# Performance work log

Hardware: AMD Instinct MI355X
Metric: run time of the kernel (lower is better)

Reference implementation:

```python
"""Hybrid bidirectional encoder block (1 layer) with parallel gated token mixers and a PEER channel mixer.

Per layer l:
  h    = RMSNorm(x)
  proj = h @ W_in            single combined projection, columns partitioned into
                             [HGRN2 q | HGRN2 i | HGRN2 f_fwd | HGRN2 f_bwd | HGRN2 out-gate |
                              conv B | conv C | conv h | memory-attn q | 3 merge gates]
  A: bidirectional HGRN2 (4 heads, state 128x128, chunkwise), group RMSNorm, swish output gate
  B: short gated conv  y = B * conv3(C * h), centred depthwise width-3
  M: 4-head cross-attention into 256 memory tokens (mem)
  each branch projected to D_MODEL, merged with per-channel sigmoid gates, one output projection
  x    = x + W_out(sum_n sigmoid(g_n) * W_n(branch_n))
  x    = x + PEER(RMSNorm(x))   8 heads, product keys 128x128 -> 16384 single-neuron experts
  y    = RMSNorm_final(x)
Inputs: x (BATCH, SEQ, D_MODEL), mem (BATCH, 256, D_MODEL), per-layer weights.
Output: (BATCH, SEQ, D_MODEL).
"""
import jax, jax.numpy as jnp
from jax import lax

D_MODEL = 1024
BATCH = 16
SEQ = 2048
DEPTH = 1

EPS = 1e-6
N_MEM = 256
BRANCH_WIDTH = 512
N_BRANCH = 3
HG_HEADS = 4
HG_DK = 128
HG_DV = 128
HG_WIDTH = HG_HEADS * HG_DV
HG_CHUNK = 64
SC_WIDTH = BRANCH_WIDTH
SC_KERNEL = 3
MX_HEADS = 4
MX_HD = 128
MX_WIDTH = MX_HEADS * MX_HD
IN_SPLITS = tuple(BRANCH_WIDTH * i for i in range(1, 10))
IN_COLS = 9 * BRANCH_WIDTH + N_BRANCH * D_MODEL
PEER_HEADS = 8
PEER_NKEYS = 128
PEER_N = PEER_NKEYS * PEER_NKEYS
PEER_DQ = 256
PEER_TOPK = 16
PEER_TOKEN_BLOCK = 128


def rms_norm(x, g):
    xf = x.astype(jnp.float32)
    y = xf * lax.rsqrt(jnp.mean(xf * xf, axis=-1, keepdims=True) + EPS)
    return (y * g.astype(jnp.float32)).astype(x.dtype)


def hgrn2_chunk_scan(q, k, v, log_f):
    """Forward-direction HGRN2 recurrence in chunkwise form (float32).
    S_t = diag(f_t) S_{t-1} + k_t v_t^T,  o_t = S_t^T q_t.
    q, k, log_f: (B, S, H, DK); v: (B, S, H, DV) -> (B, S, H, DV)."""
    B, S, H, _ = q.shape
    C = HG_CHUNK
    n = S // C
    to_chunks = lambda t: t.reshape(B, n, C, H, t.shape[-1]).transpose(0, 3, 1, 2, 4)
    q, k, v, log_f = map(to_chunks, (q, k, v, log_f))
    G = jnp.cumsum(log_f, axis=3)
    G_ref = G[:, :, :, C // 2 - 1:C // 2, :]
    q_r = q * jnp.exp(G - G_ref)
    k_r = k * jnp.exp(G_ref - G)
    scores = jnp.einsum('bhncd,bhnsd->bhncs', q_r, k_r)
    mask = jnp.tril(jnp.ones((C, C), dtype=bool))
    intra = jnp.einsum('bhncs,bhnse->bhnce', jnp.where(mask, scores, 0.0), v)
    G_last = G[:, :, :, -1:, :]
    dS = jnp.einsum('bhncd,bhnce->bhnde', k * jnp.exp(G_last - G), v)
    decay = jnp.exp(G_last[:, :, :, 0, :])

    def step(S_prev, inp):
        dS_c, dec_c = inp
        return dec_c[..., None] * S_prev + dS_c, S_prev

    S0 = jnp.zeros((B, H, q.shape[-1], v.shape[-1]), jnp.float32)
    _, S_start = lax.scan(step, S0, (jnp.moveaxis(dS, 2, 0), jnp.moveaxis(decay, 2, 0)))
    S_start = jnp.moveaxis(S_start, 0, 2)
    inter = jnp.einsum('bhncd,bhnde->bhnce', q * jnp.exp(G), S_start)
    o = intra + inter
    return o.transpose(0, 2, 3, 1, 4).reshape(B, S, H, v.shape[-1])


def hgrn2_direction(q, v, z, lb, reverse):
    """One scan direction with its own forget-gate logits z and lower bound lb."""
    B, S = z.shape[:2]
    zf = z.astype(jnp.float32)
    log_f = jnp.log(lb + (1.0 - lb) * jax.nn.sigmoid(zf))
    k = (1.0 - lb) * jax.nn.sigmoid(-zf)
    heads = lambda t: t.reshape(B, S, HG_HEADS, HG_DK)
    args = (heads(q), heads(k), v.reshape(B, S, HG_HEADS, HG_DV), heads(log_f))
    if reverse:
        args = tuple(jnp.flip(t, axis=1) for t in args)
    o = hgrn2_chunk_scan(*args)
    return jnp.flip(o, axis=1) if reverse else o


def token_mixers(h, mem, w_in, lb, hg_norm_g, sc_conv_w, mem_norm_g, w_mem_kv, w_branch, w_out):
    B, S, _ = h.shape
    proj = h @ w_in
    hq, hi, hf_fwd, hf_bwd, hg, sb, sc, sh, mq, gates = jnp.split(proj, IN_SPLITS, axis=-1)

    q = jax.nn.silu(hq.astype(jnp.float32))
    v = hi.astype(jnp.float32)
    o = hgrn2_direction(q, v, hf_fwd, lb[0], False) + hgrn2_direction(q, v, hf_bwd, lb[1], True)
    o = o * lax.rsqrt(jnp.mean(o * o, axis=-1, keepdims=True) + EPS)
    y_hg = (o.reshape(B, S, HG_WIDTH) * hg_norm_g.astype(jnp.float32)
            * jax.nn.silu(hg.astype(jnp.float32))).astype(h.dtype)

    u = sc * sh
    conv = lax.conv_general_dilated(u, sc_conv_w[:, None, :], window_strides=(1,), padding='SAME',
                                    dimension_numbers=('NWC', 'WIO', 'NWC'),
                                    feature_group_count=SC_WIDTH)
    y_sc = sb * conv

    m = rms_norm(mem, mem_norm_g)
    mk, mv = jnp.split(m @ w_mem_kv, 2, axis=-1)
    qh = mq.reshape(B, S, MX_HEADS, MX_HD)
    kh = mk.reshape(B, N_MEM, MX_HEADS, MX_HD)
    vh = mv.reshape(B, N_MEM, MX_HEADS, MX_HD)
    logits = jnp.einsum('bshd,bmhd->bhsm', qh, kh).astype(jnp.float32) * (MX_HD ** -0.5)
    p = jax.nn.softmax(logits, axis=-1).astype(h.dtype)
    y_mx = jnp.einsum('bhsm,bmhd->bshd', p, vh).reshape(B, S, MX_WIDTH)

    branches = jnp.stack([y_hg, y_sc, y_mx], axis=2)
    projected = jnp.einsum('bsnc,ncd->bsnd', branches, w_branch)
    gate = jax.nn.sigmoid(gates.reshape(B, S, N_BRANCH, D_MODEL))
    merged = jnp.sum(gate * projected, axis=2)
    return merged @ w_out


def peer(h, w_q, sub_keys, u, v):
    """Product-key retrieval over PEER_N single-neuron experts."""
    B, S, D = h.shape
    T = B * S
    hf = h.reshape(T, D)
    q = (hf @ w_q).reshape(T, PEER_HEADS, 2, PEER_DQ // 2).astype(jnp.float32)
    s = jnp.einsum('thpd,hpkd->thpk', q, sub_keys.astype(jnp.float32))
    top_s, top_i = lax.top_k(s, PEER_TOPK)
    cand_s = (top_s[:, :, 0, :, None] + top_s[:, :, 1, None, :]).reshape(T, PEER_HEADS, -1)
    cand_i = (top_i[:, :, 0, :, None] * PEER_NKEYS + top_i[:, :, 1, None, :]).reshape(T, PEER_HEADS, -1)
    best_s, best_pos = lax.top_k(cand_s, PEER_TOPK)
    expert_idx = jnp.take_along_axis(cand_i, best_pos, axis=-1)
    gate = jax.nn.softmax(best_s, axis=-1).astype(h.dtype)

    nb = T // PEER_TOKEN_BLOCK

    def block(args):
        xb, idxb, gb = args
        ub = jnp.take(u, idxb, axis=0)
        act = jax.nn.gelu(jnp.einsum('td,thkd->thk', xb, ub), approximate=False)
        vb = jnp.take(v, idxb, axis=0)
        return jnp.einsum('thk,thkd->td', gb * act, vb)

    out = lax.map(block, (hf.reshape(nb, PEER_TOKEN_BLOCK, D),
                          expert_idx.reshape(nb, PEER_TOKEN_BLOCK, PEER_HEADS, PEER_TOPK),
                          gate.reshape(nb, PEER_TOKEN_BLOCK, PEER_HEADS, PEER_TOPK)))
    return out.reshape(B, S, D)


def setup_inputs(seed: int = 0) -> dict:
    key = jax.random.key(seed)
    ks = jax.random.split(key, 20)
    f32 = jnp.float32
    nrm = lambda k, shape, scale: jax.random.normal(k, shape, f32) * scale
    gain = lambda k, shape: 1.0 + 0.05 * jax.random.normal(k, shape, f32)
    return {
        "x": nrm(ks[0], (BATCH, SEQ, D_MODEL), 1.0),
        "mem": nrm(ks[1], (BATCH, N_MEM, D_MODEL), 1.0),
        "norm_mix_g": gain(ks[2], (DEPTH, D_MODEL)),
        "w_in": nrm(ks[3], (DEPTH, D_MODEL, IN_COLS), D_MODEL ** -0.5),
        "hg_lb": nrm(ks[4], (DEPTH + 1, 2, HG_WIDTH), 0.1),
        "hg_norm_g": gain(ks[5], (DEPTH, HG_WIDTH)),
        "sc_conv_w": nrm(ks[6], (DEPTH, SC_KERNEL, SC_WIDTH), SC_KERNEL ** -0.5),
        "mem_norm_g": gain(ks[7], (DEPTH, D_MODEL)),
        "w_mem_kv": nrm(ks[8], (DEPTH, D_MODEL, 2 * MX_WIDTH), D_MODEL ** -0.5),
        "w_branch": nrm(ks[9], (DEPTH, N_BRANCH, BRANCH_WIDTH, D_MODEL), BRANCH_WIDTH ** -0.5),
        "w_out": nrm(ks[10], (DEPTH, D_MODEL, D_MODEL), D_MODEL ** -0.5),
        "norm_ffn_g": gain(ks[11], (DEPTH, D_MODEL)),
        "peer_w_q": nrm(ks[12], (DEPTH, D_MODEL, PEER_HEADS * PEER_DQ), D_MODEL ** -0.5),
        "peer_sub_keys": nrm(ks[13], (DEPTH, PEER_HEADS, 2, PEER_NKEYS, PEER_DQ // 2), (PEER_DQ // 2) ** -0.5),
        "peer_u": nrm(ks[14], (DEPTH, PEER_N, D_MODEL), D_MODEL ** -0.5),
        "peer_v": nrm(ks[15], (DEPTH, PEER_N, D_MODEL), D_MODEL ** -0.5),
        "final_norm_g": gain(ks[16], (D_MODEL,)),
    }


def reference(x, mem, norm_mix_g, w_in, hg_lb, hg_norm_g, sc_conv_w, mem_norm_g, w_mem_kv,
              w_branch, w_out, norm_ffn_g, peer_w_q, peer_sub_keys, peer_u, peer_v, final_norm_g):
    lb_table = jnp.cumsum(jax.nn.softmax(hg_lb.astype(jnp.float32), axis=0), axis=0)
    for l in range(DEPTH):
        h = rms_norm(x, norm_mix_g[l])
        x = x + token_mixers(h, mem, w_in[l], lb_table[l], hg_norm_g[l], sc_conv_w[l],
                             mem_norm_g[l], w_mem_kv[l], w_branch[l], w_out[l])
        h = rms_norm(x, norm_ffn_g[l])
        x = x + peer(h, peer_w_q[l], peer_sub_keys[l], peer_u[l], peer_v[l])
    return rms_norm(x, final_norm_g)
```

## Files before the change

### kernel.hip

```cpp
#include <hip/hip_runtime.h>
#include <cstdio>
#include <cstdint>

#ifndef MK_N_LAUNCHES
#define MK_N_LAUNCHES 1
#endif

#define LAS __attribute__((address_space(3)))
#define GAS __attribute__((address_space(1)))
typedef unsigned short bf16;
typedef short bf16x8 __attribute__((ext_vector_type(8)));
typedef short s16x4 __attribute__((ext_vector_type(4)));
typedef short v4i16_t __attribute__((ext_vector_type(4)));
typedef float f32x2 __attribute__((ext_vector_type(2)));
typedef float f32x4 __attribute__((ext_vector_type(4)));
typedef float f32x16 __attribute__((ext_vector_type(16)));
typedef unsigned u32x2 __attribute__((ext_vector_type(2)));
typedef unsigned u32x4 __attribute__((ext_vector_type(4)));
typedef __bf16 bf16x2_t __attribute__((ext_vector_type(2)));
typedef GAS unsigned gu32;
#define RLX_AGENT __ATOMIC_RELAXED, __HIP_MEMORY_SCOPE_AGENT
#define DI __device__ __forceinline__

constexpr int D_MODEL = 1024, BATCH = 16, SEQ = 2048, T_ALL = BATCH * SEQ;
// ... 641 lines not shown
#pragma unroll
    for (int k = 0; k < 8; ++k) hw[k] = *(const unsigned*)(proj + (size_t)(8 * w + k) * PC + C_HG + h * 128 + 2 * lane);
    __syncthreads();
    LAS float* O = (LAS float*)(lds + O_OFF);
#pragma unroll
    for (int i = 0; i < 16; ++i) O[(32 * ct + crow(i, hh)) * OS + 32 * et + r] = o[i];
    __syncthreads();
    const f32x2 gn = *(const f32x2*)(F.hg_norm_g + h * 128 + 2 * lane);
    bf16* yhg = (bf16*)(F.ws + WS_YHG);
    const int a16 = (lane ^ 16) << 2, a32 = (lane ^ 32) << 2;
#pragma unroll
    for (int k = 0; k < 8; ++k) { const int c = 8 * w + k; const f32x2 v = *(const LAS f32x2*)(O + c * OS + 2 * lane);
        float ss = row_sum16(v.x * v.x + v.y * v.y); ss += bperm_f(a16, ss); ss += bperm_f(a32, ss);
        const float rstd = __builtin_amdgcn_rsqf(ss * (1.0f / 128.0f) + EPS);
        const float z0 = bflo(hw[k]), z1 = bfhi(hw[k]);
        const float y0 = v.x * rstd * gn.x * (z0 * fast_sig(z0)), y1 = v.y * rstd * gn.y * (z1 * fast_sig(z1));
        *(unsigned*)(yhg + (row0 + c) * 512 + h * 128 + 2 * lane) = cvtpk(y0, y1); }
    __syncthreads();
}

DI void attn_item(Frame& F, int g, int item) {
    F.refresh();
    constexpr int KS = 272, VS = 528, K_OFF = 0, V_OFF = 69632;
    LAS unsigned char* lds = F.lds;
    const int qb = item & 7, h = (item >> 3) & 3, b = item >> 5, bglob = g * BG + b;
    const bf16* Km = (const bf16*)(F.ws + WS_KMEM) + (size_t)bglob * 256 * 512 + h * 128;
    const bf16* VT = (const bf16*)(F.ws + WS_VT) + (size_t)(h * 128) * 4096 + bglob * 256;
    const int tid = F.tid;
#pragma unroll
    for (int i = 0; i < 8; ++i) { const int id = tid + 512 * i, key = id >> 4, ch = id & 15;
        *(LAS u32x4*)(lds + K_OFF + key * KS + ch * 16) = *(const u32x4*)(Km + (size_t)key * 512 + ch * 8); }
#pragma unroll
    for (int i = 0; i < 8; ++i) { const int id = tid + 512 * i, e = id >> 5, ch = id & 31;
        *(LAS u32x4*)(lds + V_OFF + e * VS + ch * 16) = *(const u32x4*)(VT + (size_t)e * 4096 + ch * 8); }
    __syncthreads();
    const int w = F.wave, lane = F.lane, r = lane & 31, hh = lane >> 5;
    const size_t qrow0 = (size_t)b * SEQ + qb * 256 + w * 32;
    const bf16* proj = (const bf16*)(F.ws + WS_PROJ);
    bf16x8 qf[8];
#pragma unroll
    for (int ks = 0; ks < 8; ++ks) qf[ks] = *(const bf16x8*)(proj + (qrow0 + r) * PC + C_MQ + h * 128 + 16 * ks + 8 * hh);
    const float scale = 0.08838834764831845f;
    float m_run = -INFINITY, l_run = 0.f;
#pragma unroll 1
    for (int kt = 0; kt < 8; ++kt) {
        f32x16 X;
#pragma unroll
        for (int i = 0; i < 16; ++i) X[i] = 0.f;
#pragma unroll
        for (int ks = 0; ks < 8; ++ks) { const bf16x8 a = *(const LAS bf16x8*)(lds + K_OFF + (32 * kt + r) * KS + (16 * ks + 8 * hh) * 2); X = MFMA32(a, qf[ks], X); }
        float tm = X[0];
#pragma unroll
        for (int i = 1; i < 16; ++i) tm = fmaxf(tm, X[i]);
        tm *= scale;
        const float mn = fmaxf(m_run, tm); float ls = 0.f;
#pragma unroll
        for (int i = 0; i < 16; ++i) ls += __expf(X[i] * scale - mn);
        l_run = l_run * __expf(m_run - mn) + ls; m_run = mn;
    }
    { const float mo = __shfl_xor(m_run, 32), lo = __shfl_xor(l_run, 32); const float m = fmaxf(m_run, mo);
      l_run = l_run * __expf(m_run - m) + lo * __expf(mo - m); m_run = m; }
    const float inv_l = 1.0f / l_run;
    f32x16 O[4];
#pragma unroll
    for (int e = 0; e < 4; ++e)
#pragma unroll
        for (int i = 0; i < 16; ++i) O[e][i] = 0.f;
#pragma unroll 1
    for (int kt = 0; kt < 8; ++kt) {
        f32x16 X;
#pragma unroll
        for (int i = 0; i < 16; ++i) X[i] = 0.f;
#pragma unroll
        for (int ks = 0; ks < 8; ++ks) { const bf16x8 a = *(const LAS bf16x8*)(lds + K_OFF + (32 * kt + r) * KS + (16 * ks + 8 * hh) * 2); X = MFMA32(a, qf[ks], X); }
#pragma unroll
        for (int i = 0; i < 16; ++i) X[i] = __expf(X[i] * scale - m_run) * inv_l;
#pragma unroll
        for (int s2 = 0; s2 < 2; ++s2) { const bf16x8 xs = pack8(X, s2);
#pragma unroll
            for (int e = 0; e < 4; ++e) { const LAS unsigned char* vp = lds + V_OFF + (32 * e + r) * VS + (32 * kt + 16 * s2 + 4 * hh) * 2;
                const bf16x8 pb = cat8(*(const LAS s16x4*)vp, *(const LAS s16x4*)(vp + 16));
                O[e] = MFMA32(xs, pb, O[e]); } }
    }
    bf16* ymx = (bf16*)(F.ws + WS_YMX);
#pragma unroll
    for (int e = 0; e < 4; ++e)
#pragma unroll
        for (int i = 0; i < 16; ++i) ymx[(qrow0 + crow(i, hh)) * 512 + h * 128 + 32 * e + r] = (bf16)f2bf(O[e][i]);
    __syncthreads();
}

DI void conv_phase(Frame& F) {
    F.refresh();
    const bf16* proj = (const bf16*)(F.ws + WS_PROJ); bf16* ysc = (bf16*)(F.ws + WS_YSC); const float* cw = F.sc_conv_w;
    const int gt = F.vcu * 512 + F.tid, NGT = F.G * 512;
    for (int id = gt; id < TG * 64; id += NGT) {
        const int c8 = id & 63, t = id >> 6, ts = t & (SEQ - 1);
        const bf16* pr = proj + (size_t)t * PC + c8 * 8;
        const u32x4 z4 = (u32x4){0u, 0u, 0u, 0u};
        const u32x4 sb = *(const u32x4*)(pr + C_SB), c1 = *(const u32x4*)(pr + C_SC), h1 = *(const u32x4*)(pr + C_SH);
        const u32x4 c0 = ts > 0 ? *(const u32x4*)(pr - PC + C_SC) : z4, h0 = ts > 0 ? *(const u32x4*)(pr - PC + C_SH) : z4;
        const u32x4 c2 = ts < SEQ - 1 ? *(const u32x4*)(pr + PC + C_SC) : z4, h2 = ts < SEQ - 1 ? *(const u32x4*)(pr + PC + C_SH) : z4;
        const f32x4 wa0 = *(const f32x4*)(cw + c8 * 8), wa1 = *(const f32x4*)(cw + c8 * 8 + 4), wb0 = *(const f32x4*)(cw + 512 + c8 * 8), wb1 = *(const f32x4*)(cw + 512 + c8 * 8 + 4),
                    wc0 = *(const f32x4*)(cw + 1024 + c8 * 8), wc1 = *(const f32x4*)(cw + 1024 + c8 * 8 + 4);
        float y[8];
#pragma unroll
        for (int k = 0; k < 4; ++k) {
            const float w0l = k < 2 ? wa0[2 * k] : wa1[2 * k - 4], w0h = k < 2 ? wa0[2 * k + 1] : wa1[2 * k - 3];
            const float w1l = k < 2 ? wb0[2 * k] : wb1[2 * k - 4], w1h = k < 2 ? wb0[2 * k + 1] : wb1[2 * k - 3];
            const float w2l = k < 2 ? wc0[2 * k] : wc1[2 * k - 4], w2h = k < 2 ? wc0[2 * k + 1] : wc1[2 * k - 3];
            y[2 * k]     = bflo(sb[k]) * (w0l * (bflo(c0[k]) * bflo(h0[k])) + w1l * (bflo(c1[k]) * bflo(h1[k])) + w2l * (bflo(c2[k]) * bflo(h2[k])));
            y[2 * k + 1] = bfhi(sb[k]) * (w0h * (bfhi(c0[k]) * bfhi(h0[k])) + w1h * (bfhi(c1[k]) * bfhi(h1[k])) + w2h * (bfhi(c2[k]) * bfhi(h2[k]))); }
        u32x4 o; o.x = cvtpk(y[0], y[1]); o.y = cvtpk(y[2], y[3]); o.z = cvtpk(y[4], y[5]); o.w = cvtpk(y[6], y[7]);
        *(u32x4*)(ysc + (size_t)t * 512 + c8 * 8) = o;
    }
}

DI unsigned ord_key(float v, int idx) { unsigned u = __builtin_bit_cast(unsigned, v); u ^= (u >> 31) ? 0xFFFFFFFFu : 0x80000000u; return (u & 0xFFFFFF80u) | (unsigned)(127 - idx); }
DI float key_val(unsigned k) { unsigned u = k & 0xFFFFFF80u; u = (u & 0x80000000u) ? (u ^ 0x80000000u) : ~u; return __builtin_bit_cast(float, u); }
DI float dot2bf(unsigned a, unsigned b, float c) { return __builtin_amdgcn_fdot2_f32_bf16(__builtin_bit_cast(bf16x2_t, a), __builtin_bit_cast(bf16x2_t, b), c, false); }
DI float dot8(const u32x4& a, const u32x4& b, float c) { c = dot2bf(a.x, b.x, c); c = dot2bf(a.y, b.y, c); c = dot2bf(a.z, b.z, c); return dot2bf(a.w, b.w, c); }
__host__ __device__ constexpr int cand_off(int i) { return i == 0 ? 0 : i == 1 ? 16 : i == 2 ? 24 : i == 3 ? 29 : i == 4 ? 33 : i == 5 ? 36 : i == 6 ? 38 : i == 7 ? 40 : 34 + i; }
__host__ __device__ constexpr int cand_i(int c) { return c < 16 ? 0 : c < 24 ? 1 : c < 29 ? 2 : c < 33 ? 3 : c < 36 ? 4 : c < 38 ? 5 : c < 40 ? 6 : c < 42 ? 7 : c - 34; }
__host__ __device__ constexpr int cand_pos(int c) { return cand_i(c) * 16 + (c - cand_off(cand_i(c))); }

#define PEER_CE(i, j) do { const unsigned hi_ = max(k[i], k[j]), lo_ = min(k[i], k[j]); k[i] = hi_; k[j] = lo_; } while (0)
DI void peer_topk_first(const float* srow, LAS float* ssc, LAS int* six, int lane) {
    const int gq = lane >> 4, li = lane & 15;
    const float* sl = srow + (gq >> 1) * 256 + (gq & 1) * 128 + li * 8;
    f32x4 nva = *(const f32x4*)sl, nvb = *(const f32x4*)(sl + 4);
#pragma unroll 1
    for (int hp = 0; hp < 4; ++hp) {
        const f32x4 va = nva, vb = nvb;
        if (hp < 3) { nva = *(const f32x4*)(sl + 512 * (hp + 1)); nvb = *(const f32x4*)(sl + 512 * (hp + 1) + 4); }
        unsigned k[8];
        k[0] = ord_key(va.x, li * 8 + 0); k[1] = ord_key(va.y, li * 8 + 1); k[2] = ord_key(va.z, li * 8 + 2); k[3] = ord_key(va.w, li * 8 + 3);
        k[4] = ord_key(vb.x, li * 8 + 4); k[5] = ord_key(vb.y, li * 8 + 5); k[6] = ord_key(vb.z, li * 8 + 6); k[7] = ord_key(vb.w, li * 8 + 7);
        PEER_CE(0, 1); PEER_CE(2, 3); PEER_CE(4, 5); PEER_CE(6, 7); PEER_CE(0, 2); PEER_CE(1, 3); PEER_CE(4, 6); PEER_CE(5, 7); PEER_CE(1, 2); PEER_CE(5, 6);
        PEER_CE(0, 4); PEER_CE(1, 5); PEER_CE(2, 6); PEER_CE(3, 7); PEER_CE(2, 4); PEER_CE(3, 5); PEER_CE(1, 2); PEER_CE(3, 4); PEER_CE(5, 6);
        unsigned mine = 0u;
#pragma unroll
        for (int rd = 0; rd < 16; ++rd) {
            const unsigned m = row_max16(k[0]);
            mine = (li == rd) ? m : mine;
            const bool wn = (k[0] == m);
            k[0] = wn ? k[1] : k[0]; k[1] = wn ? k[2] : k[1]; k[2] = wn ? k[3] : k[2]; k[3] = wn ? k[4] : k[3];
            k[4] = wn ? k[5] : k[4]; k[5] = wn ? k[6] : k[5]; k[6] = wn ? k[7] : k[6]; k[7] = wn ? 0u : k[7];
        }
        const int o = ((2 * hp + (gq >> 1)) * 2 + (gq & 1)) * 16 + li;
        ssc[o] = key_val(mine); six[o] = 127 - (int)(mine & 127u);
    }
}
DI void peer_topk_second(const LAS float* ssc, const LAS int* six, LAS int* widx, LAS float* wgate, int lane, int emask, int hd_lo, int hd_hi) {
    const int ci = cand_i(lane), cj = lane - cand_off(ci); const bool cvalid = lane < 50;
    const int a16 = (lane ^ 16) << 2, a32 = (lane ^ 32) << 2;
#pragma unroll 2
    for (int hd = hd_lo; hd < hd_hi; ++hd) {
        const float a = ssc[(hd * 2) * 16 + ci], bq = ssc[(hd * 2 + 1) * 16 + cj];
        const int ia = six[(hd * 2) * 16 + ci], ib = six[(hd * 2 + 1) * 16 + cj];
        const float cs = a + bq;
        unsigned ck = __builtin_bit_cast(unsigned, cs); ck ^= (ck >> 31) ? 0xFFFFFFFFu : 0x80000000u; ck = cvalid ? ((ck & ~63u) | (unsigned)(63 - lane)) : 0u;
        int rank = 0;
#pragma unroll
        for (int c2 = 0; c2 < 50; ++c2) { const unsigned k2 = (unsigned)__builtin_amdgcn_readlane((int)ck, c2); rank += (int)(k2 > ck); }
        const bool sel = cvalid && rank < 16;
        const float mx = __builtin_bit_cast(float, __builtin_amdgcn_readlane(__builtin_bit_cast(int, cs), 0));
        const float ev = sel ? __builtin_amdgcn_exp2f((cs - mx) * 1.4426950408889634f) : 0.f;
        float sum = row_sum16(ev); sum += bperm_f(a16, sum); sum += bperm_f(a32, sum);
        if (sel) { widx[hd * 16 + rank] = ((ia * 128 + ib) & emask) * 512  ; wgate[hd * 16 + rank] = ev * __builtin_amdgcn_rcpf(sum); }
    }
}
#undef PEER_CE

constexpr float PEER_QSTEP = 0.35f;
constexpr float PEER_U_SCALE = 32.0f / PEER_QSTEP;
constexpr float PEER_UF4_SCALE = 64.0f;
constexpr float PEER_H4_SCALE = 2.0f;
#ifndef PROBE_SKIP
#define PROBE_SKIP 0
#endif
#define PSKIP(b) ((PROBE_SKIP >> (b)) & 1 && dry)
#ifndef PROBE_NODMA
#define PROBE_NODMA 0
#endif
#ifndef PROBE_EMASK
#define PROBE_EMASK 16383
#endif
#ifndef PEER_VARIANT
#define PEER_VARIANT 0
#endif
#ifndef PEER_R
#define PEER_R 16
#endif
#if PEER_R == 32
#define PEER_RM4 28
#elif PEER_R == 16
#define PEER_RM4 12
#elif PEER_R == 64
#define PEER_RM4 60
#endif
constexpr int PEER_NPROD = 2, PEER_NCONS = 8 - PEER_NPROD, PEER_CPP = PEER_NCONS / PEER_NPROD;
constexpr int PEER_NQ = 2 * PEER_NCONS;
#ifndef PEER_HP
#define PEER_HP 5
#endif
constexpr int PEER_SLOT_BYTES = 3072;
constexpr int PEER_FLAG_OFF = PEER_NQ * PEER_SLOT_BYTES, PEER_PRIV_OFF = PEER_FLAG_OFF + 64, PEER_PRIV_BYTES = 2560, PEER_RING_OFF = 53248;
static_assert(PEER_PRIV_OFF + PEER_NCONS * PEER_PRIV_BYTES <= PEER_RING_OFF && PEER_RING_OFF + PEER_NCONS * PEER_R * 1024 <= MISC_OFF && PEER_R <= 64 && (PEER_R & (PEER_R - 1)) == 0 && PEER_NCONS % PEER_NPROD == 0, "PEER LDS map");
DI void glds16(const void* gsrc, unsigned lds_dst) { unsigned keep;
    asm volatile("s_mov_b32 %0, m0\n\ts_mov_b32 m0, %2\n\ts_nop 0\n\tglobal_load_lds_dwordx4 %1, off\n\ts_mov_b32 m0, %0" : "=&s"(keep) : "v"(gsrc), "s"(lds_dst) : "memory"); }
DI void glds16s(const void* sbase, unsigned voff, unsigned lds_dst) { unsigned keep;
    asm volatile("s_mov_b32 %0, m0\n\ts_mov_b32 m0, %3\n\ts_nop 0\n\tglobal_load_lds_dwordx4 %1, %2\n\ts_mov_b32 m0, %0" : "=&s"(keep) : "v"(voff), "s"(sbase), "s"(lds_dst) : "memory"); }
DI void glds16s_x4(const void* sbase, unsigned v0, unsigned v1, unsigned v2, unsigned v3, unsigned lds_dst) { unsigned keep;
    asm volatile("s_mov_b32 %0, m0\n\ts_mov_b32 m0, %6\n\ts_nop 0\n\tglobal_load_lds_dwordx4 %1, %5\n\tglobal_load_lds_dwordx4 %2, %5 offset:1024\n\tglobal_load_lds_dwordx4 %3, %5 offset:2048\n\tglobal_load_lds_dwordx4 %4, %5 offset:3072\n\ts_mov_b32 m0, %0"
                 : "=&s"(keep) : "v"(v0), "v"(v1), "v"(v2), "v"(v3), "s"(sbase), "s"(lds_dst) : "memory"); }
#define PEER_STR2(x) #x
#define PEER_STR(x) PEER_STR2(x)
typedef int i32x4 __attribute__((ext_vector_type(4)));
typedef int i32x8 __attribute__((ext_vector_type(8)));
DI void peer_phase(Frame& F, int tg, bool dry) {
    F.refresh();
    __syncthreads();
    const int lane = F.lane, wv = F.wave;
    volatile LAS unsigned* flags = (volatile LAS unsigned*)(F.lds + PEER_FLAG_OFF);
    if (F.tid <= PEER_NQ) flags[F.tid] = 0u;
    __syncthreads();
    const int NPG = F.G * PEER_NPROD;
    if (wv < PEER_NPROD) {
        const int pg = F.vcu * PEER_NPROD + wv;
        int i = 0;
        for (int tl = pg; tl < TG; tl += NPG, ++i) {
            float tch0 = 0.f;
            if (tl + NPG < TG) tch0 = ((const float*)(F.ws + WS_S) + (size_t)(tl + NPG) * 2048)[lane * 32];
            const int q = PEER_NPROD * i + wv, slot = q % PEER_NQ;
            LAS float* ssc = (LAS float*)(F.lds + slot * PEER_SLOT_BYTES); LAS int* six = (LAS int*)(F.lds + slot * PEER_SLOT_BYTES + 1024);
            while (flags[slot] != 0u) __builtin_amdgcn_s_sleep(2);
            asm volatile("" ::: "memory");
            if (!PSKIP(0)) peer_topk_first((const float*)(F.ws + WS_S) + (size_t)tl * 2048, ssc, six, lane);
            if (PEER_HP > 0 && !PSKIP(1)) peer_topk_second(ssc, six, (LAS int*)(F.lds + slot * PEER_SLOT_BYTES + 2048), (LAS float*)(F.lds + slot * PEER_SLOT_BYTES + 2560), lane, dry ? PROBE_EMASK : 16383, 0, PEER_HP);
            asm volatile("s_waitcnt lgkmcnt(0)" :: "v"(tch0) : "memory");
            if (lane == 0) flags[slot] = (unsigned)q + 1u;
        }
    } else {
        const unsigned char* Ub = F.ws + WS_U; const unsigned char* Vb = F.ws + WS_V; const unsigned lo16 = 16u * (unsigned)(lane & 31);
        const int a16 = (lane ^ 16) << 2, a32 = (lane ^ 32) << 2; const int grp = lane >> 4;
        const int cidx = wv - PEER_NPROD;
        LAS int* sidx = (LAS int*)(F.lds + PEER_PRIV_OFF + cidx * PEER_PRIV_BYTES); LAS float* sgate = (LAS float*)(F.lds + PEER_PRIV_OFF + cidx * PEER_PRIV_BYTES + 512);
        LAS unsigned char* ring = F.lds + PEER_RING_OFF + cidx * (PEER_R * 1024);
        const unsigned ringb = (unsigned)(uintptr_t)ring;
        LAS unsigned char* hrow = F.lds + PEER_PRIV_OFF + cidx * PEER_PRIV_BYTES + 1536;
        unsigned usw[4];
#pragma unroll
        for (int q = 0; q < 4; ++q) usw[q] = 16u * (unsigned)((lane & 31) ^ (2 * q + (lane >> 5))) + (4096u - 1024u * q);
        const LAS unsigned char* uadr[4];
#pragma unroll
        for (int j = 0; j < 4; ++j) uadr[j] = ring + (lane & 15) * 512 + 64 * (j ^ ((lane & 15) >> 2)) + 16 * (grp ^ (lane & 3));
        const int NQTOK = PEER_NPROD * (TG / NPG);
        float gf[16];
#pragma unroll
        for (int cb = 0; cb < 16; ++cb) gf[cb] = F.final_norm_g[lane + 64 * cb];
#define PEER_TICKET(qv) do { int q_ = 0; if (lane == 0) q_ = (int)__hip_atomic_fetch_add((LAS unsigned*)(F.lds + PEER_FLAG_OFF) + PEER_NQ, 1u, __ATOMIC_RELAXED, __HIP_MEMORY_SCOPE_WORKGROUP); qv = __builtin_amdgcn_readfirstlane(q_); } while (0)
#define PEER_TOKEN(qv) ((size_t)tg * TG + (size_t)(F.vcu * PEER_NPROD + ((qv) % PEER_NPROD) + ((qv) / PEER_NPROD) * NPG))
#define PEER_PREFETCH(qv) do { if ((qv) < NQTOK) { const size_t tp_ = PEER_TOKEN(qv); pssp = ((const float*)(F.ws + WS_SSP) + tp_ * 16)[lane & 15]; \
                const bf16* xr_ = (const bf16*)(F.ws + WS_XG) + tp_ * 1024 + 16 * lane; pw0 = *(const u32x4*)xr_; pw1 = *(const u32x4*)(xr_ + 8); } } while (0)
        float pssp = 0.f; u32x4 pw0 = {0u, 0u, 0u, 0u}, pw1 = {0u, 0u, 0u, 0u};
        int q; PEER_TICKET(q); PEER_PREFETCH(q);
        for (;;) {
            if (q >= NQTOK) break;
            const int tl = F.vcu * PEER_NPROD + (q % PEER_NPROD) + (q / PEER_NPROD) * NPG;
            const size_t t = (size_t)tg * TG + tl;
            float tch1 = 0.f, tch2 = 0.f, tch3 = 0.f;
            if (q + PEER_NCONS < NQTOK) { const size_t tn = PEER_TOKEN(q + PEER_NCONS); tch1 = (F.out + tn * 1024)[(lane & 31) * 32];
                tch2 = ((const float*)((const bf16*)(F.ws + WS_XG) + tn * 1024))[(lane & 15) * 32]; tch3 = ((const float*)(F.ws + WS_SSP) + tn * 16)[lane & 15]; }
            const float hs = __builtin_amdgcn_rsqf(row_sum16(pssp) * (1.0f / 1024.0f) + EPS) * PEER_H4_SCALE;
            { const u32x4 w0 = pw0, w1 = pw1;
              u32x2 hq;
              hq.x = __builtin_amdgcn_cvt_scalef32_pk_fp4_f32(0u, bflo(w0[0]) * hs, bfhi(w0[0]) * hs, 1.0f, 0); hq.x = __builtin_amdgcn_cvt_scalef32_pk_fp4_f32(hq.x, bflo(w0[1]) * hs, bfhi(w0[1]) * hs, 1.0f, 1);
              hq.x = __builtin_amdgcn_cvt_scalef32_pk_fp4_f32(hq.x, bflo(w0[2]) * hs, bfhi(w0[2]) * hs, 1.0f, 2); hq.x = __builtin_amdgcn_cvt_scalef32_pk_fp4_f32(hq.x, bflo(w0[3]) * hs, bfhi(w0[3]) * hs, 1.0f, 3);
              hq.y = __builtin_amdgcn_cvt_scalef32_pk_fp4_f32(0u, bflo(w1[0]) * hs, bfhi(w1[0]) * hs, 1.0f, 0); hq.y = __builtin_amdgcn_cvt_scalef32_pk_fp4_f32(hq.y, bflo(w1[1]) * hs, bfhi(w1[1]) * hs, 1.0f, 1);
              hq.y = __builtin_amdgcn_cvt_scalef32_pk_fp4_f32(hq.y, bflo(w1[2]) * hs, bfhi(w1[2]) * hs, 1.0f, 2); hq.y = __builtin_amdgcn_cvt_scalef32_pk_fp4_f32(hq.y, bflo(w1[3]) * hs, bfhi(w1[3]) * hs, 1.0f, 3);
              *(LAS u32x2*)(hrow + 8 * lane) = hq; }
            const float ascale = 1.0f / (PEER_H4_SCALE * PEER_UF4_SCALE);
            const int slot = q % PEER_NQ;
            while (flags[slot] != (unsigned)q + 1u) __builtin_amdgcn_s_sleep(2);
            asm volatile("" ::: "memory");
            if (PEER_HP > 0) { if (lane < 16 * PEER_HP) { sidx[lane] = ((const LAS int*)(F.lds + slot * PEER_SLOT_BYTES + 2048))[lane]; sgate[lane] = ((const LAS float*)(F.lds + slot * PEER_SLOT_BYTES + 2560))[lane]; }
                if (PEER_HP > 4 && lane < 16 * PEER_HP - 64) { sidx[64 + lane] = ((const LAS int*)(F.lds + slot * PEER_SLOT_BYTES + 2048))[64 + lane]; sgate[64 + lane] = ((const LAS float*)(F.lds + slot * PEER_SLOT_BYTES + 2560))[64 + lane]; } }
            if (PEER_HP < 8 && !PSKIP(1)) peer_topk_second((const LAS float*)(F.lds + slot * PEER_SLOT_BYTES), (const LAS int*)(F.lds + slot * PEER_SLOT_BYTES + 1024), sidx, sgate, lane, dry ? PROBE_EMASK : 16383, PEER_HP, 8);
            asm volatile("s_waitcnt lgkmcnt(0)" ::: "memory");
            if (lane == 0) flags[slot] = 0u;
#define PEER_LOADIDX(tile) do { const LAS int* ip_ = sidx + 16 * (tile) + (lane >> 5); _Pragma("unroll") for (int j_ = 0; j_ < 8; ++j_) nx[j_] = (unsigned)ip_[2 * j_]; } while (0)
#define PEER_ISSUE8U(tile) do { if (PROBE_NODMA && dry) break; const unsigned rs_ = (unsigned)__builtin_amdgcn_readfirstlane((int)(ringb + (unsigned)((tile) & 1) * 8192u)); \
                glds16s_x4(Ub - 4096, nx[0] + usw[0], nx[1] + usw[1], nx[2] + usw[2], nx[3] + usw[3], rs_); \
                glds16s_x4(Ub - 4096, nx[4] + (usw[0] ^ 128u), nx[5] + (usw[1] ^ 128u), nx[6] + (usw[2] ^ 128u), nx[7] + (usw[3] ^ 128u), rs_ + 4096u); } while (0)
#define PEER_ISSUE8V(tile) do { if (PROBE_NODMA && dry) break; const unsigned rs_ = (unsigned)__builtin_amdgcn_readfirstlane((int)(ringb + (unsigned)((tile) & 1) * 8192u)); \
                glds16s_x4(Vb - 4096, nx[0] + lo16 + 4096u, nx[1] + lo16 + 3072u, nx[2] + lo16 + 2048u, nx[3] + lo16 + 1024u, rs_); \
                glds16s_x4(Vb - 4096, nx[4] + lo16 + 4096u, nx[5] + lo16 + 3072u, nx[6] + lo16 + 2048u, nx[7] + lo16 + 1024u, rs_ + 4096u); } while (0)
            unsigned nx[8];
            PEER_LOADIDX(0); PEER_ISSUE8U(0); PEER_LOADIDX(1); PEER_ISSUE8U(1); PEER_LOADIDX(2);
            i32x4 hA[8];
#pragma unroll
            for (int ks = 0; ks < 8; ++ks) hA[ks] = *(const LAS i32x4*)(hrow + 64 * ks + 16 * grp);
            float dotA = 0.f, dotB = 0.f;
#pragma unroll 1
            for (int tp = PSKIP(2) ? 4 : 0; tp < 4; ++tp) {
#pragma unroll
                for (int par = 0; par < 2; ++par) { const int tt = 2 * tp + par;
                    asm volatile("s_waitcnt vmcnt(8)" ::: "memory");
                    f32x4 acc = {0.f, 0.f, 0.f, 0.f};
#pragma unroll
                    for (int ks = 0; ks < 8; ++ks) { const i32x4 b_ = *(const LAS i32x4*)(uadr[ks & 3] + 256 * (ks >> 2) + 8192 * par);
                        const i32x8 b8_ = {b_.x, b_.y, b_.z, b_.w, 0, 0, 0, 0};
                        const i32x8 a8_ = {hA[ks].x, hA[ks].y, hA[ks].z, hA[ks].w, 0, 0, 0, 0};
                        acc = __builtin_amdgcn_mfma_scale_f32_16x16x128_f8f6f4(a8_, b8_, acc, 4  , 4  , 0, 127, 0, 127); }
                    dotA = (tt == grp) ? acc[0] : dotA; dotB = (tt == grp + 4) ? acc[0] : dotB;
                    __builtin_amdgcn_sched_barrier(0);
                    if (tp < 3) PEER_ISSUE8U(tt + 2); else PEER_ISSUE8V(tt + 2);
                    PEER_LOADIDX((tt + 3) & 7);
                    __builtin_amdgcn_sched_barrier(0); }
            }
            unsigned loA, hiA, loB, hiB; float bscA, bscB;
            { const float av = dotA * ascale, bv = dotB * ascale;
              const float cA = sgate[lane] * (0.5f * av * (1.0f + erff(av * 0.70710678118654752f))), cB = sgate[64 + lane] * (0.5f * bv * (1.0f + erff(bv * 0.70710678118654752f)));
              const float mxA = __builtin_bit_cast(float, row_max16(__builtin_bit_cast(unsigned, fabsf(cA)))), mxB = __builtin_bit_cast(float, row_max16(__builtin_bit_cast(unsigned, fabsf(cB))));
              const float qsA = mxA > 0.f ? 7.0f * __builtin_amdgcn_rcpf(mxA) : 0.f, qsB = mxB > 0.f ? 7.0f * __builtin_amdgcn_rcpf(mxB) : 0.f;
              const unsigned cqA = ((unsigned)(int)__builtin_rintf(cA * qsA) & 15u) << (4 * (lane & 7)), cqB = ((unsigned)(int)__builtin_rintf(cB * qsB) & 15u) << (4 * (lane & 7));
              loA = (lane & 8) ? 0u : cqA; hiA = (lane & 8) ? cqA : 0u; loB = (lane & 8) ? 0u : cqB; hiB = (lane & 8) ? cqB : 0u;
              loA |= dpp_u<0xB1>(loA); loA |= dpp_u<0x4E>(loA); loA |= dpp_u<0x141>(loA); loA |= dpp_u<0x140>(loA);
              hiA |= dpp_u<0xB1>(hiA); hiA |= dpp_u<0x4E>(hiA); hiA |= dpp_u<0x141>(hiA); hiA |= dpp_u<0x140>(hiA);
              loB |= dpp_u<0xB1>(loB); loB |= dpp_u<0x4E>(loB); loB |= dpp_u<0x141>(loB); loB |= dpp_u<0x140>(loB);
              hiB |= dpp_u<0xB1>(hiB); hiB |= dpp_u<0x4E>(hiB); hiB |= dpp_u<0x141>(hiB); hiB |= dpp_u<0x140>(hiB);
              bscA = mxA * (1.0f / 7.0f); bscB = mxB * (1.0f / 7.0f); }
            float* xo = F.out + t * 1024 + lane;
            float* xst = dry ? (float*)(F.ws + WS_PROJ + (128u << 20)) + (size_t)tl * 1024 + lane : xo;
            float xa[16];
#pragma unroll
            for (int cb = 0; cb < 16; ++cb) xa[cb] = xo[64 * cb];
            const bool early = q + 2 * PEER_NCONS < NQTOK;
            int qn = 0; if (early) { PEER_TICKET(qn); PEER_PREFETCH(qn); }
            float oacc[16];
#pragma unroll
            for (int cb = 0; cb < 16; ++cb) oacc[cb] = 0.f;
            typedef int i32x2 __attribute__((ext_vector_type(2)));
#pragma unroll 1
            for (int vb = PSKIP(3) ? 8 : 0; vb < 8; ++vb) {
                if (vb < 7) asm volatile("s_waitcnt vmcnt(8)" ::: "memory"); else asm volatile("s_waitcnt vmcnt(0)" ::: "memory");
                const int sl_ = 16 * (vb & 3);
                const int clo = __builtin_amdgcn_readlane((int)(vb < 4 ? loA : loB), sl_), chi = __builtin_amdgcn_readlane((int)(vb < 4 ? hiA : hiB), sl_);
                const float bsc = __builtin_bit_cast(float, __builtin_amdgcn_readlane(__builtin_bit_cast(int, vb < 4 ? bscA : bscB), sl_));
                const LAS unsigned char* rowp = ring + (16 * (vb & 1) + (lane & 15)) * 512 + 8 * (lane >> 4);
#pragma unroll
                for (int cb = 0; cb < 16; ++cb) {
                    const i32x2 tr = __builtin_amdgcn_ds_read_tr4_b64_v2i32((LAS i32x2*)(rowp + 32 * cb));
                    const int ai = __builtin_amdgcn_sdot8(chi, tr.y, __builtin_amdgcn_sdot8(clo, tr.x, 0, false), false);
                    oacc[cb] += (float)ai * bsc;
                }
                if (vb < 6) { PEER_ISSUE8V(vb + 2); PEER_LOADIDX((vb + 3) & 7); }
// ... 144 lines not shown
```

Measured before the change: 2.198 ms.

## Rewrite PEER second-stage top-k as 4-heads-per-wave row-max merge selection

Replaces the 50-candidate rank counting in the PEER product-key second stage with a per-16-lane selection. Each lane holds up to 8 pre-sorted candidate sums tagged with their indices, and 16 rounds of row max pop the top-16, so one wave handles four heads at once instead of one. The softmax over the selected 16 now uses DPP reductions inside a row instead of cross-row bpermutes. The PEER_HP default also changes from 5 to 0, which shifts how the top-k work is split. The candidate layout relies on the sorted structure of the sub-key scores, and index ties are broken through an 8-bit tag that overwrites the low mantissa bits.

Result: no change. 2.168 ms (-1.3%).

```diff
diff --git a/kernel.hip b/kernel.hip
--- a/kernel.hip
+++ b/kernel.hip
@@ -817,22 +817,38 @@
     }
 }
 DI void peer_topk_second(const LAS float* ssc, const LAS int* six, LAS int* widx, LAS float* wgate, int lane, int emask, int hd_lo, int hd_hi) {
-    const int ci = cand_i(lane), cj = lane - cand_off(ci); const bool cvalid = lane < 50;
-    const int a16 = (lane ^ 16) << 2, a32 = (lane ^ 32) << 2;
-#pragma unroll 2
-    for (int hd = hd_lo; hd < hd_hi; ++hd) {
-        const float a = ssc[(hd * 2) * 16 + ci], bq = ssc[(hd * 2 + 1) * 16 + cj];
+    const int grp = lane >> 4, li = lane & 15;
+    const int ri = li <= 1 ? 0 : li <= 8 ? li - 1 : 8, j0 = li == 1 ? 8 : 0;
+    const int L = li <= 2 ? 8 : li == 3 ? 5 : li == 4 ? 4 : li == 5 ? 3 : li <= 8 ? 2 : li == 9 ? 8 : 0;
+    const bool tail = li >= 9;
+    const unsigned tag0 = tail ? 255u - 128u : 255u - (unsigned)(16 * ri + j0), tstep = tail ? 16u : 1u;
+#pragma unroll 1
+    for (int hd0 = hd_lo; hd0 < hd_hi; hd0 += 4) {
+        const int hd = hd0 + grp;
+        const LAS float* A = ssc + (hd * 2) * 16; const LAS float* B = A + 16;
+        const LAS float* xp = tail ? A + 8 : B + j0;
+        const float y = tail ? B[0] : A[ri];
+        const f32x4 x0 = *(const LAS f32x4*)xp, x1 = *(const LAS f32x4*)(xp + 4);
+        unsigned k[8];
+#pragma unroll
+        for (int jj = 0; jj < 8; ++jj) { const float v = (jj < 4 ? x0[jj & 3] : x1[jj & 3]) + y; unsigned u = __builtin_bit_cast(unsigned, v); u ^= (u >> 31) ? 0xFFFFFFFFu : 0x80000000u;
+            k[jj] = jj < L ? ((u & 0xFFFFFF00u) | (tag0 - (unsigned)jj * tstep)) : 0u; }
+        unsigned mine = 0u;
+#pragma unroll
+        for (int rd = 0; rd < 16; ++rd) {
+            const unsigned m = row_max16(k[0]);
+            mine = (li == rd) ? m : mine;
+            const bool wn = (k[0] == m);
+            k[0] = wn ? k[1] : k[0]; k[1] = wn ? k[2] : k[1]; k[2] = wn ? k[3] : k[2]; k[3] = wn ? k[4] : k[3];
+            k[4] = wn ? k[5] : k[4]; k[5] = wn ? k[6] : k[5]; k[6] = wn ? k[7] : k[6]; k[7] = wn ? 0u : k[7];
+        }
+        const int tg_ = 255 - (int)(mine & 255u), ci = tg_ >> 4, cj = tg_ & 15;
+        const float cs = A[ci] + B[cj];
         const int ia = six[(hd * 2) * 16 + ci], ib = six[(hd * 2 + 1) * 16 + cj];
-        const float cs = a + bq;
-        unsigned ck = __builtin_bit_cast(unsigned, cs); ck ^= (ck >> 31) ? 0xFFFFFFFFu : 0x80000000u; ck = cvalid ? ((ck & ~63u) | (unsigned)(63 - lane)) : 0u;
-        int rank = 0;
-#pragma unroll
-        for (int c2 = 0; c2 < 50; ++c2) { const unsigned k2 = (unsigned)__builtin_amdgcn_readlane((int)ck, c2); rank += (int)(k2 > ck); }
-        const bool sel = cvalid && rank < 16;
-        const float mx = __builtin_bit_cast(float, __builtin_amdgcn_readlane(__builtin_bit_cast(int, cs), 0));
-        const float ev = sel ? __builtin_amdgcn_exp2f((cs - mx) * 1.4426950408889634f) : 0.f;
-        float sum = row_sum16(ev); sum += bperm_f(a16, sum); sum += bperm_f(a32, sum);
-        if (sel) { widx[hd * 16 + rank] = ((ia * 128 + ib) & emask) * 512  ; wgate[hd * 16 + rank] = ev * __builtin_amdgcn_rcpf(sum); }
+        float mx = cs; mx = fmaxf(mx, dpp_f<0xB1>(mx)); mx = fmaxf(mx, dpp_f<0x4E>(mx)); mx = fmaxf(mx, dpp_f<0x141>(mx)); mx = fmaxf(mx, dpp_f<0x140>(mx));
+        const float ev = __builtin_amdgcn_exp2f((cs - mx) * 1.4426950408889634f);
+        const float sum = row_sum16(ev);
+        if (hd < hd_hi) { widx[hd * 16 + li] = ((ia * 128 + ib) & emask) * 512  ; wgate[hd * 16 + li] = ev * __builtin_amdgcn_rcpf(sum); }
     }
 }
 #undef PEER_CE
@@ -867,7 +883,7 @@
 constexpr int PEER_NPROD = 2, PEER_NCONS = 8 - PEER_NPROD, PEER_CPP = PEER_NCONS / PEER_NPROD;
 constexpr int PEER_NQ = 2 * PEER_NCONS;
 #ifndef PEER_HP
-#define PEER_HP 5
+#define PEER_HP 0
 #endif
 constexpr int PEER_SLOT_BYTES = 3072;
 constexpr int PEER_FLAG_OFF = PEER_NQ * PEER_SLOT_BYTES, PEER_PRIV_OFF = PEER_FLAG_OFF + 64, PEER_PRIV_BYTES = 2560, PEER_RING_OFF = 53248;
```
